# Performance work log

Measured on AMD Instinct MI355X. Metric: run time of the kernel, lower is better.

Reference implementation:

```python
import jax
import jax.numpy as jnp
from jax import lax

D_MODEL = 1024
BATCH = 16
SEQ = 256
DEPTH = 4
DEC_BATCH = 2
DEC_SEQ = 1024
PAST_LEN = 256

GRID_W = 64
EPS = 1e-6
QBLOCK = 128
ROPE_BASE = 10000.0
H_A = 8
NOPE_DIM = 64
ROPE_DIM = 32
V_DIM = 64
QK_DIM = NOPE_DIM + ROPE_DIM
Q_RANK = 256
KV_RANK = 128
W_A = H_A * V_DIM
H_B = 4
DH_B = 128
W_B = H_B * DH_B
CHUNK = 64
W_C = 512
CONV_W = 3
H_D = 8
DH_D = 64
W_D = H_D * DH_D
WIN_R = 8
WIN_C = 16
EVEN_SPLITS = (Q_RANK, KV_RANK, ROPE_DIM, W_A, W_B, W_B, W_B, 2 * H_B, 2 * H_B, W_B, W_B)
EVEN_IN = Q_RANK + KV_RANK + ROPE_DIM + W_A + 5 * W_B + 4 * H_B
ODD_SPLITS = (W_C, W_C, W_C, W_C, W_D, W_D, W_D, W_D)
ODD_IN = 4 * W_C + 4 * W_D


def rms_norm(x, g):
    xf = x.astype(jnp.float32)
    y = xf * lax.rsqrt(jnp.mean(xf * xf, axis=-1, keepdims=True) + EPS)
    return (y * g.astype(jnp.float32)).astype(x.dtype)


def split_cols(u, sizes):
    out, start = [], 0
    for sz in sizes:
        out.append(u[..., start:start + sz])
        start += sz
    return out


def modulation(cond, w, b):
    mod = jax.nn.silu(cond) @ w + b
    shift, scale, gate = jnp.split(mod[:, None, :], 3, axis=-1)
    return shift, scale, gate


def _rotate_half(x, ang):
    cos = jnp.cos(ang)[None, :, None, :].astype(x.dtype)
    sin = jnp.sin(ang)[None, :, None, :].astype(x.dtype)
    x1, x2 = jnp.split(x, 2, axis=-1)
    return jnp.concatenate([x1 * cos - x2 * sin, x1 * sin + x2 * cos], axis=-1)


def axial_rope(x):
    n_tok = x.shape[1]
    t = jnp.arange(n_tok)
    row = (t // GRID_W).astype(jnp.float32)
    col = (t % GRID_W).astype(jnp.float32)
    nf = ROPE_DIM // 4
    inv = ROPE_BASE ** (-jnp.arange(nf, dtype=jnp.float32) / nf)
    xr, xc = jnp.split(x, 2, axis=-1)
    return jnp.concatenate([_rotate_half(xr, row[:, None] * inv), _rotate_half(xc, col[:, None] * inv)], axis=-1)


def rope_tail(x):
    return jnp.concatenate([x[..., :NOPE_DIM], axial_rope(x[..., NOPE_DIM:])], axis=-1)


def block_attention(q, k, v):
    b, sq, h, d = q.shape
    nb = sq // QBLOCK
    scale = d ** -0.5
    qb = jnp.moveaxis(q.reshape(b, nb, QBLOCK, h, d), 1, 0)

    def one_block(qblk):
        s = jnp.einsum('bqhd,bkhd->bhqk', qblk, k, preferred_element_type=jnp.float32) * scale
        p = jax.nn.softmax(s, axis=-1).astype(v.dtype)
        return jnp.einsum('bhqk,bkhd->bqhd', p, v)

    out = lax.map(one_block, qb)
    return jnp.moveaxis(out, 0, 1).reshape(b, sq, h, v.shape[-1])


def mla_keys_values(ckv, kpe, w_kv_b, k_norm):
    b, s, _ = ckv.shape
    kv = (ckv @ w_kv_b).reshape(b, s, H_A, NOPE_DIM + V_DIM)
    k_nope, v = kv[..., :NOPE_DIM], kv[..., NOPE_DIM:]
    k_pe = jnp.broadcast_to(kpe[:, :, None, :], (b, s, H_A, ROPE_DIM))
    k = rms_norm(jnp.concatenate([k_nope, k_pe], axis=-1), k_norm)
    return k, v


def mlstm_chunkwise(q, k, v, i_pre, f_pre, C0, n0, m0):
    b, s, h, d = q.shape
    nc = s // CHUNK

    def chunks(a):
        return jnp.moveaxis(a.reshape((b, nc, CHUNK) + a.shape[2:]), (1, 3), (0, 2))

    xs = (chunks(q), chunks(k * (d ** -0.5)), chunks(v), chunks(i_pre), chunks(jax.nn.log_sigmoid(f_pre)))
    tri = jnp.tril(jnp.ones((CHUNK, CHUNK), dtype=bool))

    def step(carry, inp):
        C, n, m = carry
        qc, kc, vc, ic, lf = inp
        cum = jnp.cumsum(lf, axis=-1)
        inter = cum + m[..., None]
        dmat = jnp.where(tri, cum[..., :, None] - cum[..., None, :] + ic[..., None, :], -jnp.inf)
        m_t = jnp.maximum(inter, jnp.max(dmat, axis=-1))
        w_inter = jnp.exp(inter - m_t)
        sc = jnp.einsum('bhtd,bhsd->bhts', qc, kc) * jnp.exp(dmat - m_t[..., None])
        num = w_inter[..., None] * jnp.einsum('bhtd,bhde->bhte', qc, C) + jnp.einsum('bhts,bhse->bhte', sc, vc)
        qn = w_inter * jnp.einsum('bhtd,bhd->bht', qc, n) + jnp.sum(sc, axis=-1)
        h_out = num / jnp.maximum(jnp.abs(qn), jnp.exp(-m_t))[..., None]
        cum_last = cum[..., -1]
        dec = cum_last[..., None] - cum + ic
        m_new = jnp.maximum(cum_last + m, jnp.max(dec, axis=-1))
        w_state = jnp.exp(cum_last + m - m_new)
        wk = jnp.exp(dec - m_new[..., None])
        C_new = w_state[..., None, None] * C + jnp.einsum('bhs,bhsd,bhse->bhde', wk, kc, vc)
        n_new = w_state[..., None] * n + jnp.einsum('bhs,bhsd->bhd', wk, kc)
        return (C_new, n_new, m_new), h_out

    final, hs = lax.scan(step, (C0, n0, m0), xs)
    h_seq = jnp.moveaxis(hs, (0, 2), (1, 3)).reshape(b, s, h, d)
    return final, h_seq


def mlstm_bidirectional(q, k, v, i_pre, f_pre, C0, n0, m0):
    dt = q.dtype
    q, k, v, i_pre, f_pre = (a.astype(jnp.float32) for a in (q, k, v, i_pre, f_pre))
    C0, n0, m0 = (a.astype(jnp.float32) for a in (C0, n0, m0))
    (Cf, nf, mf), h_f = mlstm_chunkwise(q, k, v, i_pre[:, :, 0], f_pre[:, :, 0], C0[:, 0], n0[:, 0], m0[:, 0])

    def flip(a):
        return jnp.flip(a, axis=1)

    (Cb, nb, mb), h_b = mlstm_chunkwise(flip(q), flip(k), flip(v), flip(i_pre[:, :, 1]), flip(f_pre[:, :, 1]),
                                        C0[:, 1], n0[:, 1], m0[:, 1])
    h = (h_f + flip(h_b)).astype(dt)
    return h, jnp.stack([Cf, Cb], axis=1), jnp.stack([nf, nb], axis=1), jnp.stack([mf, mb], axis=1)


def short_conv(u, w, bias):
    up = jnp.pad(u, ((0, 0), (1, 1), (0, 0)))
    return up[:, :-2] * w[0] + up[:, 1:-1] * w[1] + up[:, 2:] * w[2] + bias


def neighbourhood_attention(q, k, v, k_ctx, v_ctx, rpb):
    b, n, h, d = q.shape
    rows = n // GRID_W
    kr = min(WIN_R, rows)
    scale = d ** -0.5
    r = jnp.arange(rows)
    band = jnp.clip(r - kr // 2, 0, rows - kr)[:, None] + jnp.arange(kr)[None, :]
    col = jnp.arange(GRID_W)
    c0 = jnp.clip(col - WIN_C // 2, 0, GRID_W - WIN_C)
    col_ok = (col[None, :] >= c0[:, None]) & (col[None, :] < c0[:, None] + WIN_C)
    dr = band - r[:, None] + (WIN_R - 1)
    dc = jnp.clip(col[None, :] - col[:, None], -(WIN_C - 1), WIN_C - 1) + (WIN_C - 1)
    bias = rpb[:, dr[:, None, :, None], dc[None, :, None, :]].astype(jnp.float32)
    qg = q.reshape(b, rows, GRID_W, h, d)
    kg = k.reshape(b, rows, GRID_W, h, d)[:, band]
    vg = v.reshape(b, rows, GRID_W, h, d)[:, band].reshape(b, rows, kr * GRID_W, h, d)
    s_win = jnp.einsum('brqhd,brkwhd->bhrqkw', qg, kg, preferred_element_type=jnp.float32) * scale + bias[None]
    s_win = jnp.where(col_ok[None, None, None, :, None, :], s_win, -jnp.inf).reshape(b, h, rows, GRID_W, kr * GRID_W)
    s_ctx = jnp.einsum('brqhd,bkhd->bhrqk', qg, k_ctx, preferred_element_type=jnp.float32) * scale
    p = jax.nn.softmax(jnp.concatenate([s_win, s_ctx], axis=-1), axis=-1).astype(v.dtype)
    p_win, p_ctx = p[..., :kr * GRID_W], p[..., kr * GRID_W:]
    out = jnp.einsum('bhrqk,brkhd->brqhd', p_win, vg) + jnp.einsum('bhrqk,bkhd->brqhd', p_ctx, v_ctx)
    return out.reshape(b, n, h, d)


def even_mixer(h, lp, ctx=None):
    b, s, _ = h.shape
    qa, kva, kpe, g_a, q_m, k_m, v_m, i_m, f_m, o_m, g_m = split_cols(h @ lp['w_in'], EVEN_SPLITS)
    q = rms_norm((rms_norm(qa, lp['q_a_norm']) @ lp['w_q_b']).reshape(b, s, H_A, QK_DIM), lp['q_norm'])
    ckv = rms_norm(kva, lp['kv_a_norm'])
    k, v = mla_keys_values(ckv, kpe, lp['w_kv_b'], lp['k_norm'])
    i_pre = i_m.reshape(b, s, 2, H_B) + lp['b_i']
    f_pre = f_m.reshape(b, s, 2, H_B) + lp['b_f']
    if ctx is None:
        C0 = jnp.zeros((b, 2, H_B, DH_B, DH_B), jnp.float32)
        n0 = jnp.zeros((b, 2, H_B, DH_B), jnp.float32)
        m0 = jnp.zeros((b, 2, H_B), jnp.float32)
    else:
        ckv_c, kpe_c, C0, n0, m0 = ctx
        q, k = rope_tail(q), rope_tail(k)
        k_c, v_c = mla_keys_values(ckv_c, kpe_c, lp['w_kv_b'], lp['k_norm'])
        k = jnp.concatenate([k_c, k], axis=1)
        v = jnp.concatenate([v_c, v], axis=1)
    att = block_attention(q, k, v).reshape(b, s, W_A) * jax.nn.silu(g_a)
    hm, C_fin, n_fin, m_fin = mlstm_bidirectional(
        q_m.reshape(b, s, H_B, DH_B), k_m.reshape(b, s, H_B, DH_B), v_m.reshape(b, s, H_B, DH_B),
        i_pre, f_pre, C0, n0, m0)
    hm = rms_norm(hm, lp['h_norm'].reshape(H_B, DH_B)).reshape(b, s, W_B)
    hm = hm * jax.nn.sigmoid(o_m) * jax.nn.silu(g_m)
    out = jnp.concatenate([att, hm], axis=-1) @ lp['w_out']
    return out, (ckv, kpe, C_fin.astype(h.dtype), n_fin.astype(h.dtype), m_fin.astype(h.dtype))


def odd_mixer(h, lp, ctx=None):
    b, s, _ = h.shape
    xc, bc, cc, g_c, q_d, k_d, v_d, g_d = split_cols(h @ lp['w_in'], ODD_SPLITS)
    conv_out = bc * short_conv(cc * xc, lp['conv_w'], lp['conv_b']) * jax.nn.silu(g_c)
    q = rms_norm(q_d.reshape(b, s, H_D, DH_D), lp['q_norm'])
    k = rms_norm(k_d.reshape(b, s, H_D, DH_D), lp['k_norm'])
    v = v_d.reshape(b, s, H_D, DH_D)
    if ctx is None:
        na = block_attention(q, k, v)
    else:
        k_c, v_c = ctx
        na = neighbourhood_attention(q, k, v, k_c, v_c, lp['rpb'])
    na = na.reshape(b, s, W_D) * jax.nn.silu(g_d)
    out = jnp.concatenate([conv_out, na], axis=-1) @ lp['w_out']
    return out, (k, v)


def setup_inputs(seed: int = 0) -> dict:
    key = jax.random.key(seed)
    keys = jax.random.split(key, 48)
    ks = iter([keys[i] for i in range(48)])

    def nrm(shape, scale=1.0):
        return scale * jax.random.normal(next(ks), shape, jnp.float32)

    def gain(shape):
        return 1.0 + nrm(shape, 0.05)

    ne = (DEPTH + 1) // 2
    no = DEPTH // 2
    D = D_MODEL
    return {
        'x_prompt': nrm((BATCH, SEQ, D)),
        'x_sample': nrm((DEC_BATCH, DEC_SEQ, D)),
        'c': nrm((DEC_BATCH, D)),
        'cache_mla_ckv': nrm((DEC_BATCH, ne, PAST_LEN, KV_RANK)),
        'cache_mla_kpe': nrm((DEC_BATCH, ne, PAST_LEN, ROPE_DIM)),
        'state_mlstm_C': nrm((DEC_BATCH, ne, 2, H_B, DH_B, DH_B), 0.05),
        'state_mlstm_n': nrm((DEC_BATCH, ne, 2, H_B, DH_B), 0.05),
        'state_mlstm_m': 2.0 + nrm((DEC_BATCH, ne, 2, H_B), 0.5),
        'cache_na_k': nrm((DEC_BATCH, no, PAST_LEN, H_D, DH_D)),
        'cache_na_v': nrm((DEC_BATCH, no, PAST_LEN, H_D, DH_D)),
# ... rest of the reference not shown
```

## Files before the change

### kernel.hip

```cpp
#include <hip/hip_runtime.h>
#include <cstdio>
#include <cstdint>
#include <math.h>

#define GAS __attribute__((address_space(1)))
#define LAS __attribute__((address_space(3)))
typedef unsigned short bf16;
typedef unsigned v4u __attribute__((ext_vector_type(4)));
typedef unsigned v2u __attribute__((ext_vector_type(2)));
typedef float f32x4 __attribute__((ext_vector_type(4)));
typedef float f32x2 __attribute__((ext_vector_type(2)));
typedef float f32x16 __attribute__((ext_vector_type(16)));
typedef short bf16x8 __attribute__((ext_vector_type(8)));
typedef __bf16 bh8 __attribute__((ext_vector_type(8)));
typedef __bf16 bh2 __attribute__((ext_vector_type(2)));
typedef GAS unsigned gu32;
#define RLX_AGENT __ATOMIC_RELAXED, __HIP_MEMORY_SCOPE_AGENT
#define LDS_WAIT() asm volatile("s_waitcnt lgkmcnt(0)" ::: "memory")
#define VM_WAIT() asm volatile("s_waitcnt vmcnt(0)" ::: "memory")

constexpr int DM = 1024, NP = 4096, NS = 2048, NT = 6144;
constexpr int UE = 3584, UO = 4096;
constexpr float EPS = 1e-6f;
constexpr int CE_QA = 0, CE_KVA = 256, CE_GA = 384, CE_QM = 896, CE_KM = 1408, CE_VM = 1920, CE_OM = 2432, CE_GM = 2944, CE_KPE = 3456;
// ... 13 lines not shown
constexpr size_t WS_NAVC = 44 * MiB;
constexpr size_t WS_C0T = 45 * MiB;
constexpr size_t WS_H = 47 * MiB;
constexpr size_t WS_U = 59 * MiB;
constexpr size_t WS_Z = 107 * MiB;
constexpr size_t WS_GATES = 119 * MiB;
constexpr size_t WS_Q = 120 * MiB;
constexpr size_t WS_KM = 129 * MiB;
constexpr size_t WS_VTM = 139 * MiB;
constexpr size_t WS_VTO = 146 * MiB;
constexpr size_t WS_LT = 152 * MiB;
constexpr size_t WS_NL = 200 * MiB;
constexpr size_t WS_CTB = 201 * MiB;
constexpr size_t WS_NPV = 225 * MiB;
constexpr size_t WS_MPV = 226 * MiB;
constexpr int KROWS = 6656;

__device__ __forceinline__ unsigned pk2(float lo, float hi) { f32x2 v = {lo, hi}; bh2 b = __builtin_convertvector(v, bh2); return __builtin_bit_cast(unsigned, b); }
__device__ __forceinline__ float bf2f(unsigned u16) { return __builtin_bit_cast(float, u16 << 16); }
__device__ __forceinline__ float bflo(unsigned u) { return __builtin_bit_cast(float, u << 16); }
__device__ __forceinline__ float bfhi(unsigned u) { return __builtin_bit_cast(float, u & 0xffff0000u); }
__device__ __forceinline__ float silu_f(float x) { return x / (1.f + __expf(-x)); }
__device__ __forceinline__ float sigmoid_f(float x) { return 1.f / (1.f + __expf(-x)); }
__device__ __forceinline__ float logsigmoid_f(float x) { return fminf(x, 0.f) - log1pf(expf(-fabsf(x))); }
__device__ __forceinline__ int cond_of_row(int r) { return r < NP ? 0 : 1 + ((r - NP) >> 10); }
__device__ __forceinline__ float wave_sum(float v) {
#pragma unroll
    for (int o = 1; o < 64; o <<= 1) v += __shfl_xor(v, o);
    return v;
}
// ... 33 lines not shown
    __host__ __device__ bool next(int i, Unit& u) const {
        const long L = (long)i * G + c; if (L >= nwg) return false;
        int wgid = (int)L; { const int q = nwg / NXCD, r = nwg % NXCD, xcd = wgid % NXCD, off = wgid / NXCD; wgid = (xcd < r ? xcd * (q + 1) : r * (q + 1) + (xcd - r) * q) + off; }
        const int nig = WGM * nN, gid = wgid / nig, fm = gid * WGM, gsz = (nM - fm) < WGM ? (nM - fm) : WGM;
        u.pm = fm + ((wgid % nig) % gsz); u.pn = (wgid % nig) / gsz; return true;
    }
    __device__ __forceinline__ void a_ready(const Unit&) const {}
    __device__ __forceinline__ void done(const Unit&) const {}
};

__device__ __forceinline__ int pg8_opaque(int x) { asm volatile("" : "+v"(x)); return x; }
__device__ __forceinline__ unsigned cvt_pk_bf16(float lo, float hi) { unsigned r; asm volatile("v_cvt_pk_bf16_f32 %0, %1, %2" : "=v"(r) : "v"(lo), "v"(hi)); return r; }

struct EpiU {
    static constexpr bool PERM = true, AFTER_DRAIN = false;
    bf16_t* U; int ldu; float* gates; bf16_t* vto;
    __device__ __forceinline__ void operator()(const f32x4 (&acc)[2][2][4][2], const Unit& u, int wr, int wc, int fr, int fq) const {
        const int row0 = u.pm * BM + wr * 64 + fr, col0 = u.pn * BM + wc * 32 + 8 * fq;
        const bool dog = gates != nullptr && u.pn == 13 && wc == 1 && fq < 2;
        const bool dov = vto != nullptr && (u.pn == 12 || u.pn == 13);
#pragma unroll
        for (int ai = 0; ai < 2; ++ai)
#pragma unroll
            for (int m = 0; m < 4; ++m) {
                const int row = row0 + ai * HALF + m * 16;
#pragma unroll
                for (int bj = 0; bj < 2; ++bj) {
                    const f32x4 v0 = acc[ai][bj][m][0], v1 = acc[ai][bj][m][1];
                    const int col = col0 + bj * HALF;
                    u32x4 w; w.x = cvt_pk_bf16(v0[0], v0[1]); w.y = cvt_pk_bf16(v0[2], v0[3]); w.z = cvt_pk_bf16(v1[0], v1[1]); w.w = cvt_pk_bf16(v1[2], v1[3]);
                    *(u32x4*)(U + (size_t)row * ldu + col) = w;
                    if (bj == 1 && dog) { float* g = gates + (size_t)row * 16 + 8 * fq; *(f32x4*)g = v0; *(f32x4*)(g + 4) = v1; }
                    if (dov) {
                        bf16_t* vp = vto + (size_t)(col - 3072) * 6144 + row;
                        vp[0] = (bf16_t)(w.x & 0xffffu); vp[6144] = (bf16_t)(w.x >> 16); vp[2 * 6144] = (bf16_t)(w.y & 0xffffu); vp[3 * 6144] = (bf16_t)(w.y >> 16);
                        vp[4 * 6144] = (bf16_t)(w.z & 0xffffu); vp[5 * 6144] = (bf16_t)(w.z >> 16); vp[6 * 6144] = (bf16_t)(w.w & 0xffffu); vp[7 * 6144] = (bf16_t)(w.w >> 16);
                    }
                }
            }
    }
};

struct EpiY {
    static constexpr bool PERM = true, AFTER_DRAIN = false;
    float* Y; const float* ysp; const float* yss; const float* mod_l;
    __device__ __forceinline__ void operator()(const f32x4 (&acc)[2][2][4][2], const Unit& u, int wr, int wc, int fr, int fq) const {
        const int row0 = u.pm * BM + wr * 64 + fr, col0 = u.pn * BM + wc * 32 + 8 * fq;
        const int cond = u.pm < 16 ? 0 : (u.pm < 20 ? 1 : 2);
        const float* gp = mod_l + cond * 3072 + 2048;
#pragma unroll
        for (int bj = 0; bj < 2; ++bj) {
// ... 263 lines not shown
#pragma unroll
            for (int w8 = 0; w8 < 8; ++w8) s += part[(w8 * 3 + r) * 64 + cc];
            ((float*)(ws + WS_MOD))[(l * 3 + r) * 3072 + j0 + cc] = s + a.in[13][l * 3072 + j0 + cc]; }
        __syncthreads();
    } else if (X.bid == 192) {
        const int pos = tid >> 3, f = tid & 7;
        const float ang = (float)pos * powf(10000.f, -(float)f / 8.f);
        float* rt = (float*)(ws + WS_ROPE);
        rt[pos * 16 + f] = cosf(ang); rt[pos * 16 + 8 + f] = sinf(ang);
    } else {
        const int nb = X.G - 193, b0 = X.bid - 193;
        const float* ck = a.in[8]; const float* cv = a.in[9]; const float* c0 = a.in[5];
        bf16* nakc = (bf16*)(ws + WS_NAKC); bf16* navc = (bf16*)(ws + WS_NAVC); float* c0t = (float*)(ws + WS_C0T);
        for (int idx = b0 * NTHR + tid; idx < 524288; idx += nb * NTHR) {
            const int d = idx & 63, h = (idx >> 6) & 7, key = (idx >> 9) & 255, bj = idx >> 17;
            nakc[((size_t)(bj * 8 + h) * 256 + key) * 64 + d] = (bf16)(pk2(ck[idx] / a.in[29][(bj & 1) * 64 + d], 0.f) & 0xffffu);
            navc[((size_t)(bj * 8 + h) * 64 + d) * 256 + key] = (bf16)(pk2(cv[idx], 0.f) & 0xffffu);
            const int e = idx & 127, dd = (idx >> 7) & 127, mat = idx >> 14;
            c0t[(size_t)mat * 16384 + e * 128 + dd] = c0[idx];
        }
    }
    LAS float* scr = (LAS float*)(X.lds + 32768 + wave * 8448);
    const int gw = X.bid * NWAVES + wave, NGW = X.G * NWAVES;
    for (int it = gw; it < 10048; it += NGW) {
        if (it < 3584) { const int j = it / 1792, r = it % 1792, nb = r % 112, kb = r / 112;
            transpose_item(a.in[14] + (size_t)j * 1024 * 3504, 3504, 1024, (bf16*)(ws + WS_WTEV) + (size_t)j * 3584 * 1024, kb * 64, nb * 32,
                           map_even(2 * nb) < 0 ? -1 : map_even(2 * nb) * 16, map_even(2 * nb + 1) < 0 ? -1 : map_even(2 * nb + 1) * 16, scr, lane);
        } else if (it < 7680) { const int q = it - 3584, j = q / 2048, r = q % 2048, nb = r % 128, kb = r / 128;
            transpose_item(a.in[25] + (size_t)j * 1024 * 4096, 4096, 1024, (bf16*)(ws + WS_WTOD) + (size_t)j * 4096 * 1024, kb * 64, nb * 32, nb * 32, nb * 32 + 16, scr, lane);
        } else if (it < 9728) { const int q = it - 7680, l = q / 512, r = q % 512, nb = r % 32, kb = r / 32;
            const float* src = (l & 1) ? a.in[31] + (size_t)(l >> 1) * 1024 * 1024 : a.in[24] + (size_t)(l >> 1) * 1024 * 1024;
            transpose_item(src, 1024, 1024, (bf16*)(ws + WS_WTOUT) + (size_t)l * 1024 * 1024, kb * 64, nb * 32, nb * 32, nb * 32 + 16, scr, lane);
// ... 149 lines not shown
        for (int fb = 0; fb < 2; ++fb)
#pragma unroll
            for (int tb = 0; tb < 2; ++tb) { ak[fb][tb] = mfma32(wk[fb], xf[tb], ak[fb][tb]); av[tb][fb] = mfma32(xf[tb], wv[fb], av[tb][fb]); }
    }
    const bool sample_own = own && R0 >= NP;
#pragma unroll
    for (int tb = 0; tb < 2; ++tb) {
        const int tok = 32 * tb + r;
        float kp[16]; float ss = 0.f;
#pragma unroll
        for (int g = 0; g < 4; ++g) { const f32x4 q4 = *(const f32x4*)(kpes + tok * 32 + 16 * hh + 4 * g); kp[4 * g] = q4.x; kp[4 * g + 1] = q4.y; kp[4 * g + 2] = q4.z; kp[4 * g + 3] = q4.w; }
#pragma unroll
        for (int i = 0; i < 16; ++i) ss += kp[i] * kp[i] + ak[0][tb][i] * ak[0][tb][i] + ak[1][tb][i] * ak[1][tb][i];
        ss += __shfl_xor(ss, 32);
        const float rstd = rsqrtf(ss * (1.f / 96.f) + EPS);
        bf16* kdst = KM + (size_t)(krow0 + tok) * 768 + w * 96;
#pragma unroll
        for (int fb = 0; fb < 2; ++fb)
#pragma unroll
            for (int g = 0; g < 4; ++g) { const int f0 = 32 * fb + 8 * g + 4 * hh; const f32x4 gn = *(const f32x4*)(kn + f0);
                st4bf(kdst + f0, ak[fb][tb][4 * g] * rstd * gn.x, ak[fb][tb][4 * g + 1] * rstd * gn.y, ak[fb][tb][4 * g + 2] * rstd * gn.z, ak[fb][tb][4 * g + 3] * rstd * gn.w); }
#pragma unroll
        for (int g = 0; g < 4; ++g) { const f32x4 gn = *(const f32x4*)(kn + 64 + 16 * hh + 4 * g);
            kp[4 * g] *= rstd * gn.x; kp[4 * g + 1] *= rstd * gn.y; kp[4 * g + 2] *= rstd * gn.z; kp[4 * g + 3] *= rstd * gn.w; }
        if (sample_own) {
            const int tp = (R0 - NP + tok) & 1023; const int pos = hh == 0 ? (tp >> 6) : (tp & 63);
            const float* rp = rope + pos * 16;
#pragma unroll
            for (int i = 0; i < 8; ++i) { const float cs = rp[i], sn = rp[8 + i], x1 = kp[i], x2 = kp[8 + i]; kp[i] = x1 * cs - x2 * sn; kp[8 + i] = x1 * sn + x2 * cs; }
        }
#pragma unroll
        for (int g = 0; g < 4; ++g) st4bf(kdst + 64 + 16 * hh + 4 * g, kp[4 * g], kp[4 * g + 1], kp[4 * g + 2], kp[4 * g + 3]);
#pragma unroll
        for (int fb = 0; fb < 2; ++fb) { bf16* vdst = VTM + (size_t)(w * 64 + 32 * fb + r) * KROWS + krow0 + 32 * tb + 4 * hh;
#pragma unroll
            for (int g = 0; g < 4; ++g) st4bf(vdst + 8 * g, av[tb][fb][4 * g], av[tb][fb][4 * g + 1], av[tb][fb][4 * g + 2], av[tb][fb][4 * g + 3]); }
    }
    __syncthreads();
}

struct AttnState { f32x16 o0, o1; float m, l; };
__device__ __forceinline__ void attn_init(AttnState& st) {
#pragma unroll
    for (int i = 0; i < 16; ++i) { st.o0[i] = 0.f; st.o1[i] = 0.f; }
    st.m = -1e30f; st.l = 0.f;
}
template <int NKS> struct KVf { bh8 k[NKS]; bh8 v[4]; };
template <int NKS> __device__ __forceinline__ void load_kv(KVf<NKS>& f, const bf16* krow, const bf16* vt, size_t VP) {
#pragma unroll
    for (int ks = 0; ks < NKS; ++ks) f.k[ks] = ld16(krow + 16 * ks);
    f.v[0] = ld2x8(vt, vt + 8); f.v[1] = ld2x8(vt + 16, vt + 24);
    f.v[2] = ld2x8(vt + 32 * VP, vt + 32 * VP + 8); f.v[3] = ld2x8(vt + 32 * VP + 16, vt + 32 * VP + 24);
}
template <int NKS>
__device__ __forceinline__ void attn_compute(AttnState& st, const bh8* qf, const KVf<NKS>& f, const float* rk, int hh, bool na, int kc0, int dr, int cq, int c0, const float* rpbs) {
    f32x16 s;
#pragma unroll
    for (int i = 0; i < 16; ++i) s[i] = 0.f;
#pragma unroll
    for (int ks = 0; ks < NKS; ++ks) s = mfma32(f.k[ks], qf[ks], s);
    if (rk) {
#pragma unroll
        for (int g = 0; g < 4; ++g) { const f32x4 rv = *(const f32x4*)(rk + 8 * g + 4 * hh); s[4 * g] *= rv.x; s[4 * g + 1] *= rv.y; s[4 * g + 2] *= rv.z; s[4 * g + 3] *= rv.w; }
    }
    if (na) {
#pragma unroll
        for (int i = 0; i < 16; ++i) { const int kc = kc0 + crow(i, hh); const bool ok = kc >= c0 && kc < c0 + 16;
// ... 49 lines not shown
    }
    __syncthreads();
}

__device__ __forceinline__ void unit_mla_attn(const Args& a, const Ctx& X, int u) {
    const bf16* U = (const bf16*)(a.ws + WS_U); const bf16* Q = (const bf16*)(a.ws + WS_Q); const bf16* KM = (const bf16*)(a.ws + WS_KM); const bf16* VTM = (const bf16*)(a.ws + WS_VTM);
    bf16* Z = (bf16*)(a.ws + WS_Z);
    const int tid = opaque_v(X.tid), lane = tid & 63, w = opaque_s(X.wave), r = lane & 31, hh = lane >> 5;
    int h, q0, kb0, nkb; const bool samp = u < 256;
    if (samp) { const int bs = u >> 7, qg = u & 15; h = (u >> 4) & 7; q0 = NP + bs * 1024 + 64 * qg + 32 * (w >> 2); kb0 = NP + bs * 1280 + 320 * (w & 3); nkb = 10; }
    else { const int v = u - 256, b = v >> 4, qh = v & 1; h = (v >> 1) & 7; q0 = b * 256 + 128 * qh + 32 * (w >> 1); kb0 = b * 256 + 128 * (w & 1); nkb = 4; }
    bh8 qf[6];
#pragma unroll
    for (int ks = 0; ks < 6; ++ks) qf[ks] = ld16(Q + (size_t)(q0 + r) * 768 + h * 96 + 16 * ks + 8 * hh);
    AttnState st; attn_init(st);
    const bf16* kp = KM + (size_t)(kb0 + r) * 768 + h * 96 + 8 * hh;
    const bf16* vp = VTM + (size_t)(h * 64 + r) * KROWS + kb0 + 4 * hh;
    KVf<6> fa, fb;
    load_kv<6>(fa, kp, vp, KROWS);
    for (int kb = 0; kb < nkb; kb += 2) {
        load_kv<6>(fb, kp + (size_t)(kb + 1) * 32 * 768, vp + (kb + 1) * 32, KROWS);
        attn_compute<6>(st, qf, fa, nullptr, hh, false, 0, 0, 0, 0, nullptr);
        if (kb + 2 < nkb) load_kv<6>(fa, kp + (size_t)(kb + 2) * 32 * 768, vp + (kb + 2) * 32, KROWS);
        attn_compute<6>(st, qf, fb, nullptr, hh, false, 0, 0, 0, 0, nullptr);
    }
    const int row = q0 + r;
    if (samp) attn_merge_store<4>(st, (float*)X.ldsg, w, lane, U + (size_t)row * UE + CE_GA + h * 64, Z + (size_t)row * DM + h * 64);
    else attn_merge_store<2>(st, (float*)X.ldsg, w, lane, U + (size_t)row * UE + CE_GA + h * 64, Z + (size_t)row * DM + h * 64);
}

__device__ __forceinline__ void load_q64(const bf16* qrow  , const float* qnorm, const float* knorm, int hh, bh8* qa) {
    float x[4][8]; float ss = 0.f;
#pragma unroll
    for (int ks = 0; ks < 4; ++ks) { const v4u raw = *(const v4u*)(qrow + 16 * ks + 8 * hh);
        x[ks][0] = bflo(raw.x); x[ks][1] = bfhi(raw.x); x[ks][2] = bflo(raw.y); x[ks][3] = bfhi(raw.y); x[ks][4] = bflo(raw.z); x[ks][5] = bfhi(raw.z); x[ks][6] = bflo(raw.w); x[ks][7] = bfhi(raw.w);
#pragma unroll
        for (int e = 0; e < 8; ++e) ss += x[ks][e] * x[ks][e]; }
    ss += __shfl_xor(ss, 32);
// ... 25 lines not shown
      if (qh == 0) {
          const bf16* vp = U + (size_t)(R0 + key) * UO + CO_VD + h * 64 + 32 * half;
          float* ok = a.out + O_NK + ((size_t)(b * 2 + j) * 256 + key) * 512 + h * 64 + 32 * half; float* ov = a.out + O_NV + ((size_t)(b * 2 + j) * 256 + key) * 512 + h * 64 + 32 * half;
#pragma unroll
          for (int q = 0; q < 8; ++q) { const f32x4 g = *(const f32x4*)(knorm + 32 * half + 4 * q);
              *(f32x4*)(ok + 4 * q) = (f32x4){kx[4 * q] * rstd * g.x, kx[4 * q + 1] * rstd * g.y, kx[4 * q + 2] * rstd * g.z, kx[4 * q + 3] * rstd * g.w}; }
#pragma unroll
          for (int q = 0; q < 4; ++q) { const v4u vr = *(const v4u*)(vp + 8 * q);
              *(f32x4*)(ov + 8 * q) = (f32x4){bflo(vr.x), bfhi(vr.x), bflo(vr.y), bfhi(vr.y)}; *(f32x4*)(ov + 8 * q + 4) = (f32x4){bflo(vr.z), bfhi(vr.z), bflo(vr.w), bfhi(vr.w)}; }
      } }
    __syncthreads();
    const int row = R0 + 128 * qh + 32 * (w >> 1) + r, kb0 = R0 + 128 * (w & 1);
    bh8 qa[4];
    load_q64(U + (size_t)row * UO + CO_QD + h * 64, qnorm, knorm, hh, qa);
    AttnState st; attn_init(st);
    const bf16* kp = U + (size_t)(kb0 + r) * UO + CO_KD + h * 64 + 8 * hh;
    const bf16* vp = VTO + (size_t)(h * 64 + r) * NT + kb0 + 4 * hh;
    const float* rkp = rk + 128 * (w & 1);
    KVf<4> fa, fb;
    load_kv<4>(fa, kp, vp, NT);
#pragma unroll
    for (int kb = 0; kb < 4; kb += 2) {
        load_kv<4>(fb, kp + (size_t)(kb + 1) * 32 * UO, vp + (kb + 1) * 32, NT);
        attn_compute<4>(st, qa, fa, rkp + 32 * kb, hh, false, 0, 0, 0, 0, nullptr);
        if (kb + 2 < 4) load_kv<4>(fa, kp + (size_t)(kb + 2) * 32 * UO, vp + (kb + 2) * 32, NT);
        attn_compute<4>(st, qa, fb, rkp + 32 * (kb + 1), hh, false, 0, 0, 0, 0, nullptr);
    }
    attn_merge_store<2>(st, part, w, lane, U + (size_t)row * UO + CO_GD + h * 64, Z + (size_t)row * DM + 512 + h * 64);
}

__device__ __forceinline__ void na_block_ptrs(int g, int rb, int R0s, int h, int r, int hh, const bf16* U, const bf16* VTO, const bf16* kc, const bf16* vc,
                                              const bf16*& kp, const bf16*& vp, size_t& VP, int& rki, bool& win, int& kc0, int& bi) {
    if (g < 8) { kp = kc + (size_t)(32 * g + r) * 64 + 8 * hh; vp = vc + (size_t)r * 256 + 32 * g + 4 * hh; VP = 256; rki = 512 + 32 * g; win = false; kc0 = 0; bi = 0; }
    else { const int i = (g - 8) >> 1, xk = g & 1; const int tok0 = (rb + i) * 64 + 32 * xk;
        kp = U + (size_t)(R0s + tok0 + r) * UO + CO_KD + h * 64 + 8 * hh; vp = VTO + (size_t)(h * 64 + r) * NT + R0s + tok0 + 4 * hh; VP = NT; rki = i * 64 + 32 * xk; win = true; kc0 = 32 * xk; bi = i; }
}
__device__ __forceinline__ void unit_na(const Args& a, const Ctx& X, int j, int u) {
    const bf16* U = (const bf16*)(a.ws + WS_U); const bf16* VTO = (const bf16*)(a.ws + WS_VTO); bf16* Z = (bf16*)(a.ws + WS_Z);
    const float* qnorm = a.in[28] + j * 64; const float* knorm = a.in[29] + j * 64;
    float* part = (float*)X.ldsg; float* rk = part + 8 * 2048 + 512;
    float* rpbs = rk + 768;
    const int bs = u >> 7, h = (u >> 4) & 7, rr = u & 15, tid = opaque_v(X.tid), lane = tid & 63, w = opaque_s(X.wave), r = lane & 31, hh = lane >> 5, R0s = NP + bs * 1024;
    const int rb = rr - 4 < 0 ? 0 : (rr - 4 > 8 ? 8 : rr - 4);
    { const bf16* kp = U + (size_t)(R0s + rb * 64 + tid) * UO + CO_KD + h * 64; float ss = 0.f;
#pragma unroll
      for (int q = 0; q < 8; ++q) { const v4u kr = *(const v4u*)(kp + 8 * q);
          const float k0 = bflo(kr.x), k1 = bfhi(kr.x), k2 = bflo(kr.y), k3 = bfhi(kr.y), k4 = bflo(kr.z), k5 = bfhi(kr.z), k6 = bflo(kr.w), k7 = bfhi(kr.w);
          ss += (k0 * k0 + k1 * k1) + (k2 * k2 + k3 * k3) + (k4 * k4 + k5 * k5) + (k6 * k6 + k7 * k7); }
      rk[tid] = rsqrtf(ss * (1.f / 64.f) + EPS);
      if (tid < 256) rk[512 + tid] = 1.f;
      if (tid < 465) rpbs[tid] = a.in[30][(size_t)(j * 8 + h) * 465 + tid]; }
    __syncthreads();
    const int xq = w >> 2, kpart = w & 3, tok = rr * 64 + 32 * xq + r, cq = 32 * xq + r;
    const int c0 = cq - 8 < 0 ? 0 : (cq - 8 > 48 ? 48 : cq - 8);
    const int row = R0s + tok;
    bh8 qa[4];
    load_q64(U + (size_t)row * UO + CO_QD + h * 64, qnorm, knorm, hh, qa);
    AttnState st; attn_init(st);
    const bf16* kc = (const bf16*)(a.ws + WS_NAKC) + (size_t)((bs * 2 + j) * 8 + h) * 256 * 64;
    const bf16* vc = (const bf16*)(a.ws + WS_NAVC) + (size_t)((bs * 2 + j) * 8 + h) * 64 * 256;
    const int g0 = 6 * kpart;
    KVf<4> fa, fb;
    const bf16 *kpa, *vpa, *kpb, *vpb; size_t VPa, VPb; int rka, rkb, kca, kcb, bia, bib; bool wa, wb;
    na_block_ptrs(g0, rb, R0s, h, r, hh, U, VTO, kc, vc, kpa, vpa, VPa, rka, wa, kca, bia);
    load_kv<4>(fa, kpa, vpa, VPa);
#pragma unroll 1
    for (int g = 0; g < 6; g += 2) {
        na_block_ptrs(g0 + g + 1, rb, R0s, h, r, hh, U, VTO, kc, vc, kpb, vpb, VPb, rkb, wb, kcb, bib);
        load_kv<4>(fb, kpb, vpb, VPb);
        attn_compute<4>(st, qa, fa, rk + rka, hh, wa, kca, rb + bia - rr + 7, cq, c0, rpbs);
        if (g + 2 < 6) { na_block_ptrs(g0 + g + 2, rb, R0s, h, r, hh, U, VTO, kc, vc, kpa, vpa, VPa, rka, wa, kca, bia); load_kv<4>(fa, kpa, vpa, VPa); }
        attn_compute<4>(st, qa, fb, rk + rkb, hh, wb, kcb, rb + bib - rr + 7, cq, c0, rpbs);
    }
    attn_merge_store<4>(st, part, w, lane, U + (size_t)row * UO + CO_GD + h * 64, Z + (size_t)row * DM + 512 + h * 64);
}
__device__ __forceinline__ float scan_incl_sum(float v, int lane) {
#pragma unroll
    for (int o = 1; o < 64; o <<= 1) { const float t = __shfl_up(v, o); if (lane >= o) v += t; }
    return v;
}
__device__ __forceinline__ float scan_incl_max(float v, int lane) {
#pragma unroll
    for (int o = 1; o < 64; o <<= 1) { const float t = __shfl_up(v, o); if (lane >= o) v = fmaxf(v, t); }
    return v;
}
__device__ __forceinline__ float scan_incl_max_rev(float v, int lane) {
// ... 226 lines not shown
#pragma unroll
        for (int q = 0; q < 4; ++q) { x[i][2 * q] = bflo(xr[q]) * bflo(cr[q]); x[i][2 * q + 1] = bfhi(xr[q]) * bfhi(cr[q]); } }
#pragma unroll
    for (int i = 0; i < 4; ++i) { const unsigned br[4] = {bc[i].x, bc[i].y, bc[i].z, bc[i].w}, gr[4] = {gc[i].x, gc[i].y, gc[i].z, gc[i].w};
        float o[8];
#pragma unroll
        for (int e = 0; e < 8; ++e) { const float bv = (e & 1) ? bfhi(br[e >> 1]) : bflo(br[e >> 1]), gv = (e & 1) ? bfhi(gr[e >> 1]) : bflo(gr[e >> 1]);
            const float cv = x[i][e] * w0[e] + x[i + 1][e] * w1[e] + x[i + 2][e] * w2[e] + cb[e];
            o[e] = bv * cv * silu_f(gv); }
        v4u z; z.x = pk2(o[0], o[1]); z.y = pk2(o[2], o[3]); z.z = pk2(o[4], o[5]); z.w = pk2(o[6], o[7]);
        *(v4u*)(Z + (size_t)(r0 + i) * DM + cg) = z; }
}

constexpr int NPHASES = 21;

__device__ __forceinline__ void phase_gemm1(const Args& a, const Ctx& X, int l) {
    const int j = l >> 1; const bool even = (l & 1) == 0;
    pg8::Gemm g{(const bf16*)(a.ws + WS_H), even ? (const bf16*)(a.ws + WS_WTEV) + (size_t)j * 3584 * 1024 : (const bf16*)(a.ws + WS_WTOD) + (size_t)j * 4096 * 1024, NT, even ? UE : UO, DM};
    pg8::StaticOrder S; S.init(NT, even ? UE : UO, X.G, X.bid);
    pg8::EpiU E{(bf16*)(a.ws + WS_U), even ? UE : UO, even ? (float*)(a.ws + WS_GATES) : nullptr, even ? nullptr : (bf16*)(a.ws + WS_VTO)};
    pg8::gemm_phase<pg8::EpiU, pg8::StaticOrder, true, true>(X.lds, g, S, E);
}
__device__ __forceinline__ void phase_gemm2(const Args& a, const Ctx& X, int l) {
    pg8::Gemm g{(const bf16*)(a.ws + WS_Z), (const bf16*)(a.ws + WS_WTOUT) + (size_t)l * 1024 * 1024, NT, DM, DM};
    pg8::StaticOrder S; S.init(NT, DM, X.G, X.bid);
    pg8::EpiY E{a.out, l == 0 ? a.in[0] : a.out, l == 0 ? a.in[1] : a.out + (size_t)NP * DM, (const float*)(a.ws + WS_MOD) + l * 3 * 3072};
    pg8::gemm_phase<pg8::EpiY, pg8::StaticOrder, true, true>(X.lds, g, S, E);
}
__device__ __forceinline__ void phase_e2(const Args& a, const Ctx& X, int j) {
    for (int u = X.bid; u < 584; u += X.G) {
        if (u < 96) unit_mla_q(a, X, j, u);
        else if (u < 192) unit_mla_kv(a, X, j, u - 96);
        else if (u < 200) unit_mla_kv(a, X, j, -1 - (u - 192));
        else { const int v = u - 200; unit_mlstm_L(a, X, j, v / 96, v % 96); }
    }
}
__device__ __forceinline__ void phase_e2b(const Args& a, const Ctx& X, int j) {
    for (int u = X.bid; u < 640; u += X.G) {
        if (u < 256) unit_mla_attn(a, X, u);
        else unit_mlstm_scan(a, X, j, u - 256);
    }
}
__device__ __forceinline__ void phase_e3(const Args& a, const Ctx& X, int j) {
    for (int u = X.bid; u < 640; u += X.G) {
        if (u < 384) unit_mlstm_out(a, X, j, u / 96, u % 96);
        else unit_mla_attn(a, X, u - 384 + 256);
    }
}
__device__ __forceinline__ void phase_o2(const Args& a, const Ctx& X, int j) {
    for (int u = X.bid; u < 704; u += X.G) {
        if (u < 256) unit_na(a, X, j, u);
        else if (u < 512) unit_odd_attn(a, X, j, u - 256);
        else unit_conv(a, X, j, u - 512);
    }
}


#ifndef REP_P0A
#define REP_P0A 1
#endif
#ifndef REP_NORM
#define REP_NORM 1
#endif
#ifndef REP_G1
#define REP_G1 1
#endif
#ifndef REP_E2
#define REP_E2 1
// ... 101 lines not shown
```

Before: 1.000 ms.

## Store attention K/V in fragment-major tiled layout for contiguous per-lane loads

Rewrites the layouts of MLA keys/values, odd-layer attention K (new KFO buffer) and V, and the neighbourhood-attention context caches into 32-token blocks pre-arranged to match MFMA operand fragments. Each lane then does contiguous 16-byte loads at a 512-element stride instead of strided row and transposed-column gathers. The producers (GEMM epilogue, MLA KV unit, cache prep) write scattered addresses instead, and a new workspace region is added. Per-unit repeat macros (default 1) are also added for profiling.

After: 921.9 us. -7.8%, faster.

```diff
diff --git a/kernel.hip b/kernel.hip
--- a/kernel.hip
+++ b/kernel.hip
@@ -51,6 +51,7 @@
 constexpr size_t WS_CTB = 201 * MiB;
 constexpr size_t WS_NPV = 225 * MiB;
 constexpr size_t WS_MPV = 226 * MiB;
+constexpr size_t WS_KFO = 227 * MiB;
 constexpr int KROWS = 6656;
 
 __device__ __forceinline__ unsigned pk2(float lo, float hi) { f32x2 v = {lo, hi}; bh2 b = __builtin_convertvector(v, bh2); return __builtin_bit_cast(unsigned, b); }
@@ -114,11 +115,12 @@
 
 struct EpiU {
     static constexpr bool PERM = true, AFTER_DRAIN = false;
-    bf16_t* U; int ldu; float* gates; bf16_t* vto;
+    bf16_t* U; int ldu; float* gates; bf16_t* vto; bf16_t* kfo;
     __device__ __forceinline__ void operator()(const f32x4 (&acc)[2][2][4][2], const Unit& u, int wr, int wc, int fr, int fq) const {
         const int row0 = u.pm * BM + wr * 64 + fr, col0 = u.pn * BM + wc * 32 + 8 * fq;
         const bool dog = gates != nullptr && u.pn == 13 && wc == 1 && fq < 2;
         const bool dov = vto != nullptr && (u.pn == 12 || u.pn == 13);
+        const bool dok = kfo != nullptr && (u.pn == 10 || u.pn == 11);
 #pragma unroll
         for (int ai = 0; ai < 2; ++ai)
 #pragma unroll
@@ -131,10 +133,12 @@
                     u32x4 w; w.x = cvt_pk_bf16(v0[0], v0[1]); w.y = cvt_pk_bf16(v0[2], v0[3]); w.z = cvt_pk_bf16(v1[0], v1[1]); w.w = cvt_pk_bf16(v1[2], v1[3]);
                     *(u32x4*)(U + (size_t)row * ldu + col) = w;
                     if (bj == 1 && dog) { float* g = gates + (size_t)row * 16 + 8 * fq; *(f32x4*)g = v0; *(f32x4*)(g + 4) = v1; }
-                    if (dov) {
-                        bf16_t* vp = vto + (size_t)(col - 3072) * 6144 + row;
-                        vp[0] = (bf16_t)(w.x & 0xffffu); vp[6144] = (bf16_t)(w.x >> 16); vp[2 * 6144] = (bf16_t)(w.y & 0xffffu); vp[3 * 6144] = (bf16_t)(w.y >> 16);
-                        vp[4 * 6144] = (bf16_t)(w.z & 0xffffu); vp[5 * 6144] = (bf16_t)(w.z >> 16); vp[6 * 6144] = (bf16_t)(w.w & 0xffffu); vp[7 * 6144] = (bf16_t)(w.w >> 16);
+                    if (dok) { const int cc = col - 2560, hd = cc >> 6, d = cc & 63;
+                        *(u32x4*)(kfo + ((size_t)((row >> 5) * 8 + hd) * 4 + (d >> 4)) * 512 + (((d >> 3) & 1) * 32 + (row & 31)) * 8) = w; }
+                    if (dov) { const int cc = col - 3072, hd = cc >> 6, dv = cc & 63, t16 = row & 15;
+                        bf16_t* vp = vto + ((size_t)((row >> 5) * 8 + hd) * 4 + (dv >> 5) * 2 + ((row >> 4) & 1)) * 512 + (((t16 >> 2) & 1) * 32 + (dv & 31)) * 8 + 4 * (t16 >> 3) + (t16 & 3);
+                        vp[0] = (bf16_t)(w.x & 0xffffu); vp[8] = (bf16_t)(w.x >> 16); vp[16] = (bf16_t)(w.y & 0xffffu); vp[24] = (bf16_t)(w.y >> 16);
+                        vp[32] = (bf16_t)(w.z & 0xffffu); vp[40] = (bf16_t)(w.z >> 16); vp[48] = (bf16_t)(w.w & 0xffffu); vp[56] = (bf16_t)(w.w >> 16);
                     }
                 }
             }
@@ -428,8 +432,9 @@
         bf16* nakc = (bf16*)(ws + WS_NAKC); bf16* navc = (bf16*)(ws + WS_NAVC); float* c0t = (float*)(ws + WS_C0T);
         for (int idx = b0 * NTHR + tid; idx < 524288; idx += nb * NTHR) {
             const int d = idx & 63, h = (idx >> 6) & 7, key = (idx >> 9) & 255, bj = idx >> 17;
-            nakc[((size_t)(bj * 8 + h) * 256 + key) * 64 + d] = (bf16)(pk2(ck[idx] / a.in[29][(bj & 1) * 64 + d], 0.f) & 0xffffu);
-            navc[((size_t)(bj * 8 + h) * 64 + d) * 256 + key] = (bf16)(pk2(cv[idx], 0.f) & 0xffffu);
+            { const size_t blk = ((size_t)(bj * 8 + h) * 8 + (key >> 5)) * 4; const int kr = key & 31, t16 = key & 15;
+              nakc[(blk + (d >> 4)) * 512 + (((d >> 3) & 1) * 32 + kr) * 8 + (d & 7)] = (bf16)(pk2(ck[idx] / a.in[29][(bj & 1) * 64 + d], 0.f) & 0xffffu);
+              navc[(blk + (d >> 5) * 2 + (kr >> 4)) * 512 + (((t16 >> 2) & 1) * 32 + (d & 31)) * 8 + 4 * (t16 >> 3) + (t16 & 3)] = (bf16)(pk2(cv[idx], 0.f) & 0xffffu); }
             const int e = idx & 127, dd = (idx >> 7) & 127, mat = idx >> 14;
             c0t[(size_t)mat * 16384 + e * 128 + dd] = c0[idx];
         }
@@ -609,12 +614,12 @@
         for (int i = 0; i < 16; ++i) ss += kp[i] * kp[i] + ak[0][tb][i] * ak[0][tb][i] + ak[1][tb][i] * ak[1][tb][i];
         ss += __shfl_xor(ss, 32);
         const float rstd = rsqrtf(ss * (1.f / 96.f) + EPS);
-        bf16* kdst = KM + (size_t)(krow0 + tok) * 768 + w * 96;
+        bf16* kdst = KM + ((size_t)(((krow0 >> 5) + tb) * 8 + w) * 6) * 512 + r * 8;
 #pragma unroll
         for (int fb = 0; fb < 2; ++fb)
 #pragma unroll
             for (int g = 0; g < 4; ++g) { const int f0 = 32 * fb + 8 * g + 4 * hh; const f32x4 gn = *(const f32x4*)(kn + f0);
-                st4bf(kdst + f0, ak[fb][tb][4 * g] * rstd * gn.x, ak[fb][tb][4 * g + 1] * rstd * gn.y, ak[fb][tb][4 * g + 2] * rstd * gn.z, ak[fb][tb][4 * g + 3] * rstd * gn.w); }
+                st4bf(kdst + (2 * fb + (g >> 1)) * 512 + (g & 1) * 256 + 4 * hh, ak[fb][tb][4 * g] * rstd * gn.x, ak[fb][tb][4 * g + 1] * rstd * gn.y, ak[fb][tb][4 * g + 2] * rstd * gn.z, ak[fb][tb][4 * g + 3] * rstd * gn.w); }
 #pragma unroll
         for (int g = 0; g < 4; ++g) { const f32x4 gn = *(const f32x4*)(kn + 64 + 16 * hh + 4 * g);
             kp[4 * g] *= rstd * gn.x; kp[4 * g + 1] *= rstd * gn.y; kp[4 * g + 2] *= rstd * gn.z; kp[4 * g + 3] *= rstd * gn.w; }
@@ -625,11 +630,11 @@
             for (int i = 0; i < 8; ++i) { const float cs = rp[i], sn = rp[8 + i], x1 = kp[i], x2 = kp[8 + i]; kp[i] = x1 * cs - x2 * sn; kp[8 + i] = x1 * sn + x2 * cs; }
         }
 #pragma unroll
-        for (int g = 0; g < 4; ++g) st4bf(kdst + 64 + 16 * hh + 4 * g, kp[4 * g], kp[4 * g + 1], kp[4 * g + 2], kp[4 * g + 3]);
-#pragma unroll
-        for (int fb = 0; fb < 2; ++fb) { bf16* vdst = VTM + (size_t)(w * 64 + 32 * fb + r) * KROWS + krow0 + 32 * tb + 4 * hh;
-#pragma unroll
-            for (int g = 0; g < 4; ++g) st4bf(vdst + 8 * g, av[tb][fb][4 * g], av[tb][fb][4 * g + 1], av[tb][fb][4 * g + 2], av[tb][fb][4 * g + 3]); }
+        for (int g = 0; g < 4; ++g) st4bf(kdst + (4 + hh) * 512 + (g >> 1) * 256 + 4 * (g & 1), kp[4 * g], kp[4 * g + 1], kp[4 * g + 2], kp[4 * g + 3]);
+#pragma unroll
+        for (int fb = 0; fb < 2; ++fb) { bf16* vdst = VTM + ((size_t)(((krow0 >> 5) + tb) * 8 + w) * 4 + 2 * fb) * 512 + (hh * 32 + r) * 8;
+#pragma unroll
+            for (int g = 0; g < 4; ++g) st4bf(vdst + (g >> 1) * 512 + 4 * (g & 1), av[tb][fb][4 * g], av[tb][fb][4 * g + 1], av[tb][fb][4 * g + 2], av[tb][fb][4 * g + 3]); }
     }
     __syncthreads();
 }
@@ -641,11 +646,11 @@
     st.m = -1e30f; st.l = 0.f;
 }
 template <int NKS> struct KVf { bh8 k[NKS]; bh8 v[4]; };
-template <int NKS> __device__ __forceinline__ void load_kv(KVf<NKS>& f, const bf16* krow, const bf16* vt, size_t VP) {
-#pragma unroll
-    for (int ks = 0; ks < NKS; ++ks) f.k[ks] = ld16(krow + 16 * ks);
-    f.v[0] = ld2x8(vt, vt + 8); f.v[1] = ld2x8(vt + 16, vt + 24);
-    f.v[2] = ld2x8(vt + 32 * VP, vt + 32 * VP + 8); f.v[3] = ld2x8(vt + 32 * VP + 16, vt + 32 * VP + 24);
+template <int NKS> __device__ __forceinline__ void load_kv(KVf<NKS>& f, const bf16* kp, const bf16* vp) {
+#pragma unroll
+    for (int ks = 0; ks < NKS; ++ks) f.k[ks] = ld16(kp + ks * 512);
+#pragma unroll
+    for (int q = 0; q < 4; ++q) f.v[q] = ld16(vp + q * 512);
 }
 template <int NKS>
 __device__ __forceinline__ void attn_compute(AttnState& st, const bh8* qf, const KVf<NKS>& f, const float* rk, int hh, bool na, int kc0, int dr, int cq, int c0, const float* rpbs) {
@@ -725,14 +730,14 @@
 #pragma unroll
     for (int ks = 0; ks < 6; ++ks) qf[ks] = ld16(Q + (size_t)(q0 + r) * 768 + h * 96 + 16 * ks + 8 * hh);
     AttnState st; attn_init(st);
-    const bf16* kp = KM + (size_t)(kb0 + r) * 768 + h * 96 + 8 * hh;
-    const bf16* vp = VTM + (size_t)(h * 64 + r) * KROWS + kb0 + 4 * hh;
+    const bf16* kp = KM + ((size_t)((kb0 >> 5) * 8 + h) * 6) * 512 + lane * 8;
+    const bf16* vp = VTM + ((size_t)((kb0 >> 5) * 8 + h) * 4) * 512 + lane * 8;
     KVf<6> fa, fb;
-    load_kv<6>(fa, kp, vp, KROWS);
+    load_kv<6>(fa, kp, vp);
     for (int kb = 0; kb < nkb; kb += 2) {
-        load_kv<6>(fb, kp + (size_t)(kb + 1) * 32 * 768, vp + (kb + 1) * 32, KROWS);
+        load_kv<6>(fb, kp + (size_t)(kb + 1) * 8 * 6 * 512, vp + (size_t)(kb + 1) * 8 * 4 * 512);
         attn_compute<6>(st, qf, fa, nullptr, hh, false, 0, 0, 0, 0, nullptr);
-        if (kb + 2 < nkb) load_kv<6>(fa, kp + (size_t)(kb + 2) * 32 * 768, vp + (kb + 2) * 32, KROWS);
+        if (kb + 2 < nkb) load_kv<6>(fa, kp + (size_t)(kb + 2) * 8 * 6 * 512, vp + (size_t)(kb + 2) * 8 * 4 * 512);
         attn_compute<6>(st, qf, fb, nullptr, hh, false, 0, 0, 0, 0, nullptr);
     }
     const int row = q0 + r;
@@ -788,26 +793,26 @@
     bh8 qa[4];
     load_q64(U + (size_t)row * UO + CO_QD + h * 64, qnorm, knorm, hh, qa);
     AttnState st; attn_init(st);
-    const bf16* kp = U + (size_t)(kb0 + r) * UO + CO_KD + h * 64 + 8 * hh;
-    const bf16* vp = VTO + (size_t)(h * 64 + r) * NT + kb0 + 4 * hh;
+    const bf16* kp = (const bf16*)(a.ws + WS_KFO) + ((size_t)((kb0 >> 5) * 8 + h) * 4) * 512 + lane * 8;
+    const bf16* vp = VTO + ((size_t)((kb0 >> 5) * 8 + h) * 4) * 512 + lane * 8;
     const float* rkp = rk + 128 * (w & 1);
     KVf<4> fa, fb;
-    load_kv<4>(fa, kp, vp, NT);
+    load_kv<4>(fa, kp, vp);
 #pragma unroll
     for (int kb = 0; kb < 4; kb += 2) {
-        load_kv<4>(fb, kp + (size_t)(kb + 1) * 32 * UO, vp + (kb + 1) * 32, NT);
+        load_kv<4>(fb, kp + (size_t)(kb + 1) * 8 * 4 * 512, vp + (size_t)(kb + 1) * 8 * 4 * 512);
         attn_compute<4>(st, qa, fa, rkp + 32 * kb, hh, false, 0, 0, 0, 0, nullptr);
-        if (kb + 2 < 4) load_kv<4>(fa, kp + (size_t)(kb + 2) * 32 * UO, vp + (kb + 2) * 32, NT);
+        if (kb + 2 < 4) load_kv<4>(fa, kp + (size_t)(kb + 2) * 8 * 4 * 512, vp + (size_t)(kb + 2) * 8 * 4 * 512);
         attn_compute<4>(st, qa, fb, rkp + 32 * (kb + 1), hh, false, 0, 0, 0, 0, nullptr);
     }
     attn_merge_store<2>(st, part, w, lane, U + (size_t)row * UO + CO_GD + h * 64, Z + (size_t)row * DM + 512 + h * 64);
 }
 
-__device__ __forceinline__ void na_block_ptrs(int g, int rb, int R0s, int h, int r, int hh, const bf16* U, const bf16* VTO, const bf16* kc, const bf16* vc,
-                                              const bf16*& kp, const bf16*& vp, size_t& VP, int& rki, bool& win, int& kc0, int& bi) {
-    if (g < 8) { kp = kc + (size_t)(32 * g + r) * 64 + 8 * hh; vp = vc + (size_t)r * 256 + 32 * g + 4 * hh; VP = 256; rki = 512 + 32 * g; win = false; kc0 = 0; bi = 0; }
-    else { const int i = (g - 8) >> 1, xk = g & 1; const int tok0 = (rb + i) * 64 + 32 * xk;
-        kp = U + (size_t)(R0s + tok0 + r) * UO + CO_KD + h * 64 + 8 * hh; vp = VTO + (size_t)(h * 64 + r) * NT + R0s + tok0 + 4 * hh; VP = NT; rki = i * 64 + 32 * xk; win = true; kc0 = 32 * xk; bi = i; }
+__device__ __forceinline__ void na_block_ptrs(int g, int rb, int R0s, int h, int lane, const bf16* KFO, const bf16* VFO, const bf16* kc, const bf16* vc,
+                                              const bf16*& kp, const bf16*& vp, int& rki, bool& win, int& kc0, int& bi) {
+    if (g < 8) { kp = kc + (size_t)g * 4 * 512 + lane * 8; vp = vc + (size_t)g * 4 * 512 + lane * 8; rki = 512 + 32 * g; win = false; kc0 = 0; bi = 0; }
+    else { const int i = (g - 8) >> 1, xk = g & 1; const int tok0 = (rb + i) * 64 + 32 * xk; const size_t blk = ((size_t)(((R0s + tok0) >> 5) * 8 + h) * 4) * 512 + lane * 8;
+        kp = KFO + blk; vp = VFO + blk; rki = i * 64 + 32 * xk; win = true; kc0 = 32 * xk; bi = i; }
 }
 __device__ __forceinline__ void unit_na(const Args& a, const Ctx& X, int j, int u) {
     const bf16* U = (const bf16*)(a.ws + WS_U); const bf16* VTO = (const bf16*)(a.ws + WS_VTO); bf16* Z = (bf16*)(a.ws + WS_Z);
@@ -831,19 +836,20 @@
     bh8 qa[4];
     load_q64(U + (size_t)row * UO + CO_QD + h * 64, qnorm, knorm, hh, qa);
     AttnState st; attn_init(st);
-    const bf16* kc = (const bf16*)(a.ws + WS_NAKC) + (size_t)((bs * 2 + j) * 8 + h) * 256 * 64;
-    const bf16* vc = (const bf16*)(a.ws + WS_NAVC) + (size_t)((bs * 2 + j) * 8 + h) * 64 * 256;
+    const bf16* kc = (const bf16*)(a.ws + WS_NAKC) + (size_t)((bs * 2 + j) * 8 + h) * 8 * 4 * 512;
+    const bf16* vc = (const bf16*)(a.ws + WS_NAVC) + (size_t)((bs * 2 + j) * 8 + h) * 8 * 4 * 512;
+    const bf16* KFO = (const bf16*)(a.ws + WS_KFO);
     const int g0 = 6 * kpart;
     KVf<4> fa, fb;
-    const bf16 *kpa, *vpa, *kpb, *vpb; size_t VPa, VPb; int rka, rkb, kca, kcb, bia, bib; bool wa, wb;
-    na_block_ptrs(g0, rb, R0s, h, r, hh, U, VTO, kc, vc, kpa, vpa, VPa, rka, wa, kca, bia);
-    load_kv<4>(fa, kpa, vpa, VPa);
+    const bf16 *kpa, *vpa, *kpb, *vpb; int rka, rkb, kca, kcb, bia, bib; bool wa, wb;
+    na_block_ptrs(g0, rb, R0s, h, lane, KFO, VTO, kc, vc, kpa, vpa, rka, wa, kca, bia);
+    load_kv<4>(fa, kpa, vpa);
 #pragma unroll 1
     for (int g = 0; g < 6; g += 2) {
-        na_block_ptrs(g0 + g + 1, rb, R0s, h, r, hh, U, VTO, kc, vc, kpb, vpb, VPb, rkb, wb, kcb, bib);
-        load_kv<4>(fb, kpb, vpb, VPb);
+        na_block_ptrs(g0 + g + 1, rb, R0s, h, lane, KFO, VTO, kc, vc, kpb, vpb, rkb, wb, kcb, bib);
+        load_kv<4>(fb, kpb, vpb);
         attn_compute<4>(st, qa, fa, rk + rka, hh, wa, kca, rb + bia - rr + 7, cq, c0, rpbs);
-        if (g + 2 < 6) { na_block_ptrs(g0 + g + 2, rb, R0s, h, r, hh, U, VTO, kc, vc, kpa, vpa, VPa, rka, wa, kca, bia); load_kv<4>(fa, kpa, vpa, VPa); }
+        if (g + 2 < 6) { na_block_ptrs(g0 + g + 2, rb, R0s, h, lane, KFO, VTO, kc, vc, kpa, vpa, rka, wa, kca, bia); load_kv<4>(fa, kpa, vpa); }
         attn_compute<4>(st, qa, fb, rk + rkb, hh, wb, kcb, rb + bib - rr + 7, cq, c0, rpbs);
     }
     attn_merge_store<4>(st, part, w, lane, U + (size_t)row * UO + CO_GD + h * 64, Z + (size_t)row * DM + 512 + h * 64);
@@ -1100,11 +1106,42 @@
 
 constexpr int NPHASES = 21;
 
+#ifndef RU_Q
+#define RU_Q 1
+#endif
+#ifndef RU_KV
+#define RU_KV 1
+#endif
+#ifndef RU_L
+#define RU_L 1
+#endif
+#ifndef RU_ATTS
+#define RU_ATTS 1
+#endif
+#ifndef RU_SCAN
+#define RU_SCAN 1
+#endif
+#ifndef RU_OUT
+#define RU_OUT 1
+#endif
+#ifndef RU_ATTP
+#define RU_ATTP 1
+#endif
+#ifndef RU_NA
+#define RU_NA 1
+#endif
+#ifndef RU_OATT
+#define RU_OATT 1
+#endif
+#ifndef RU_CONV
+#define RU_CONV 1
+#endif
+#define REPU(n, call) for (int rp_ = 0; rp_ < (n); ++rp_) { call; }
 __device__ __forceinline__ void phase_gemm1(const Args& a, const Ctx& X, int l) {
     const int j = l >> 1; const bool even = (l & 1) == 0;
     pg8::Gemm g{(const bf16*)(a.ws + WS_H), even ? (const bf16*)(a.ws + WS_WTEV) + (size_t)j * 3584 * 1024 : (const bf16*)(a.ws + WS_WTOD) + (size_t)j * 4096 * 1024, NT, even ? UE : UO, DM};
     pg8::StaticOrder S; S.init(NT, even ? UE : UO, X.G, X.bid);
-    pg8::EpiU E{(bf16*)(a.ws + WS_U), even ? UE : UO, even ? (float*)(a.ws + WS_GATES) : nullptr, even ? nullptr : (bf16*)(a.ws + WS_VTO)};
+    pg8::EpiU E{(bf16*)(a.ws + WS_U), even ? UE : UO, even ? (float*)(a.ws + WS_GATES) : nullptr, even ? nullptr : (bf16*)(a.ws + WS_VTO), even ? nullptr : (bf16*)(a.ws + WS_KFO)};
     pg8::gemm_phase<pg8::EpiU, pg8::StaticOrder, true, true>(X.lds, g, S, E);
 }
 __device__ __forceinline__ void phase_gemm2(const Args& a, const Ctx& X, int l) {
@@ -1115,29 +1152,29 @@
 }
 __device__ __forceinline__ void phase_e2(const Args& a, const Ctx& X, int j) {
     for (int u = X.bid; u < 584; u += X.G) {
-        if (u < 96) unit_mla_q(a, X, j, u);
-        else if (u < 192) unit_mla_kv(a, X, j, u - 96);
+        if (u < 96) REPU(RU_Q, unit_mla_q(a, X, j, u))
+        else if (u < 192) REPU(RU_KV, unit_mla_kv(a, X, j, u - 96))
         else if (u < 200) unit_mla_kv(a, X, j, -1 - (u - 192));
-        else { const int v = u - 200; unit_mlstm_L(a, X, j, v / 96, v % 96); }
+        else { const int v = u - 200; REPU(RU_L, unit_mlstm_L(a, X, j, v / 96, v % 96)) }
     }
 }
 __device__ __forceinline__ void phase_e2b(const Args& a, const Ctx& X, int j) {
     for (int u = X.bid; u < 640; u += X.G) {
-        if (u < 256) unit_mla_attn(a, X, u);
-        else unit_mlstm_scan(a, X, j, u - 256);
+        if (u < 256) REPU(RU_ATTS, unit_mla_attn(a, X, u))
+        else REPU(RU_SCAN, unit_mlstm_scan(a, X, j, u - 256))
     }
 }
 __device__ __forceinline__ void phase_e3(const Args& a, const Ctx& X, int j) {
     for (int u = X.bid; u < 640; u += X.G) {
-        if (u < 384) unit_mlstm_out(a, X, j, u / 96, u % 96);
-        else unit_mla_attn(a, X, u - 384 + 256);
+        if (u < 384) REPU(RU_OUT, unit_mlstm_out(a, X, j, u / 96, u % 96))
+        else REPU(RU_ATTP, unit_mla_attn(a, X, u - 384 + 256))
     }
 }
 __device__ __forceinline__ void phase_o2(const Args& a, const Ctx& X, int j) {
     for (int u = X.bid; u < 704; u += X.G) {
-        if (u < 256) unit_na(a, X, j, u);
-        else if (u < 512) unit_odd_attn(a, X, j, u - 256);
-        else unit_conv(a, X, j, u - 512);
+        if (u < 256) REPU(RU_NA, unit_na(a, X, j, u))
+        else if (u < 512) REPU(RU_OATT, unit_odd_attn(a, X, j, u - 256))
+        else REPU(RU_CONV, unit_conv(a, X, j, u - 512))
     }
 }
 
```
